# Kernel tuning notes

Hardware: AMD Instinct MI355X
Metric: run time of the kernel (lower is better)

## Reference

```python
"""One inference step of a 4-layer YOCO-style hybrid decoder trunk (prompt group + sample group, same weights).

Layer pattern (DEPTH=4): [A, A, B, B]. Every layer is a macaron block:
  x += 0.5 * SwiGLU1(rmsnorm(x));  x += mixer(rmsnorm(x));  x += 0.5 * SwiGLU2(rmsnorm(x))
Mixer A: short gated convolution  y = W_out( B * conv3( C * U ) ),  [B|C|U] = h @ W_in (one combined projection).
Mixer B: sliding-window (128) grouped-query attention with learned per-head sinks, partial rotary
  (first quarter of head dims, theta 5e5) and QK RMS-norm. The K/V of both B layers is ONE shared
  K/V computed once from the residual stream after the last A layer (incl. its channel mixers).

Inputs:
  x_prompt   (BATCH, SEQ, D_MODEL)            positions 0..SEQ-1
  x_sample   (DEC_BATCH, DEC_SEQ, D_MODEL)    positions PAST_LEN..PAST_LEN+DEC_SEQ-1
  state_conv (N_A, DEC_BATCH, CONV_W-1, D_MODEL)  last 2 conv-input rows (C*U) per A layer
  cache_k    (DEC_BATCH, W_BUF, N_KV_HEADS, HEAD_DIM)  shared window K (normed, rotated), positions PAST_LEN-W_BUF..PAST_LEN-1
  cache_v    (DEC_BATCH, W_BUF, N_KV_HEADS, HEAD_DIM)  shared window V
  + weights.
Output tuple:
  (y_prompt (BATCH, SEQ, D_MODEL),
   y_sample (DEC_BATCH, DEC_SEQ, D_MODEL),
   new_state_conv_prompt (N_A, BATCH, CONV_W-1, D_MODEL),
   new_cache_k_prompt (BATCH, W_BUF, N_KV_HEADS, HEAD_DIM),
   new_cache_v_prompt (BATCH, W_BUF, N_KV_HEADS, HEAD_DIM),
   new_state_conv_sample (N_A, DEC_BATCH, CONV_W-1, D_MODEL),
   new_cache_k_sample (DEC_BATCH, W_BUF, N_KV_HEADS, HEAD_DIM),
   new_cache_v_sample (DEC_BATCH, W_BUF, N_KV_HEADS, HEAD_DIM))
"""
import math
import jax, jax.numpy as jnp
from jax import lax

D_MODEL = 1024
BATCH = 2
SEQ = 8192
DEPTH = 4
DEC_BATCH = 128
DEC_SEQ = 1
PAST_LEN = 8192

N_A = DEPTH // 2
N_B = DEPTH - N_A
CONV_W = 3
N_HEADS = 16
N_KV_HEADS = 4
HEAD_DIM = D_MODEL // N_HEADS
GROUP = N_HEADS // N_KV_HEADS
ROT_DIM = HEAD_DIM // 4
ROPE_THETA = 500000.0
WINDOW = 128
BLOCK = 128
D_FF = 2816
EPS = 1e-6
W_BUF = min(WINDOW, PAST_LEN)


def _rmsnorm(x, g):
    xf = x.astype(jnp.float32)
    y = xf * lax.rsqrt(jnp.mean(xf * xf, axis=-1, keepdims=True) + EPS)
    return (y * g.astype(jnp.float32)).astype(x.dtype)


def _swiglu(h, w_gate, w_up, w_down):
    return (jax.nn.silu(h @ w_gate) * (h @ w_up)) @ w_down


def _rope(x, pos):
    half = ROT_DIM // 2
    inv_freq = ROPE_THETA ** (-jnp.arange(0, ROT_DIM, 2, dtype=jnp.float32) / ROT_DIM)
    ang = pos.astype(jnp.float32)[:, None] * inv_freq[None, :]
    cos = jnp.cos(ang)[:, None, :]
    sin = jnp.sin(ang)[:, None, :]
    xr = x[..., :ROT_DIM].astype(jnp.float32)
    x1, x2 = xr[..., :half], xr[..., half:]
    rot = jnp.concatenate([x1 * cos - x2 * sin, x2 * cos + x1 * sin], axis=-1)
    return jnp.concatenate([rot.astype(x.dtype), x[..., ROT_DIM:]], axis=-1)


def _short_conv_mixer(h, conv_state, w_in, w_conv, w_out):
    S = h.shape[1]
    b, c, u = jnp.split(h @ w_in, 3, axis=-1)
    cu = c * u
    ext = jnp.concatenate([conv_state.astype(cu.dtype), cu], axis=1)
    conv = sum(w_conv[j] * ext[:, j:j + S] for j in range(CONV_W))
    y = (b * conv) @ w_out
    return y, ext[:, -(CONV_W - 1):]


def _shared_kv(x, pos, g_kv, w_kv, g_knorm):
    B, S, _ = x.shape
    kv = _rmsnorm(x, g_kv) @ w_kv
    k, v = jnp.split(kv, 2, axis=-1)
    k = k.reshape(B, S, N_KV_HEADS, HEAD_DIM)
    v = v.reshape(B, S, N_KV_HEADS, HEAD_DIM)
    k = _rope(_rmsnorm(k, g_knorm), pos)
    return k, v


def _queries(h, pos, w_q, g_qnorm):
    B, S, _ = h.shape
    q = (h @ w_q).reshape(B, S, N_HEADS, HEAD_DIM)
    return _rope(_rmsnorm(q, g_qnorm), pos)


def _sink_weights(s, valid, sinks):
    sk = sinks.astype(jnp.float32).reshape(N_KV_HEADS, GROUP)[:, :, None, None]
    s = jnp.where(valid, s, -jnp.inf)
    m = jnp.maximum(jnp.max(s, axis=-1, keepdims=True), sk)
    p = jnp.exp(s - m)
    return p / (jnp.sum(p, axis=-1, keepdims=True) + jnp.exp(sk - m))


def _banded_window_attention(q, k, v, sinks):
    B, S, _, _ = q.shape
    nblk = S // BLOCK
    qb = q.reshape(B, nblk, BLOCK, N_KV_HEADS, GROUP, HEAD_DIM)
    kb = k.reshape(B, nblk, BLOCK, N_KV_HEADS, HEAD_DIM)
    vb = v.reshape(B, nblk, BLOCK, N_KV_HEADS, HEAD_DIM)
    kk = jnp.concatenate([jnp.concatenate([jnp.zeros_like(kb[:, :1]), kb[:, :-1]], axis=1), kb], axis=2)
    vv = jnp.concatenate([jnp.concatenate([jnp.zeros_like(vb[:, :1]), vb[:, :-1]], axis=1), vb], axis=2)
    s = jnp.einsum('bnqhgd,bnshd->bnhgqs', qb, kk).astype(jnp.float32) * (1.0 / math.sqrt(HEAD_DIM))
    qi = jnp.arange(BLOCK)[:, None] + BLOCK
    kj = jnp.arange(2 * BLOCK)[None, :]
    rel = qi - kj
    band = (rel >= 0) & (rel < WINDOW)
    kpos = (jnp.arange(nblk)[:, None, None] - 1) * BLOCK + kj[None]
    valid = (band[None] & (kpos >= 0))[None, :, None, None]
    w = _sink_weights(s, valid, sinks)
    o = jnp.einsum('bnhgqs,bnshd->bnqhgd', w.astype(v.dtype), vv)
    return o.reshape(B, S, N_HEADS * HEAD_DIM)


def _cached_window_attention(q, k_new, v_new, cache_k, cache_v, sinks):
    Bd, Sd, _, _ = q.shape
    kk = jnp.concatenate([cache_k.astype(k_new.dtype), k_new], axis=1)
    vv = jnp.concatenate([cache_v.astype(v_new.dtype), v_new], axis=1)
    qg = q.reshape(Bd, Sd, N_KV_HEADS, GROUP, HEAD_DIM)
    s = jnp.einsum('bqhgd,bshd->bhgqs', qg, kk).astype(jnp.float32) * (1.0 / math.sqrt(HEAD_DIM))
    qpos = PAST_LEN + jnp.arange(Sd)
    kpos = jnp.concatenate([PAST_LEN - W_BUF + jnp.arange(W_BUF), PAST_LEN + jnp.arange(Sd)])
    rel = qpos[:, None] - kpos[None, :]
    valid = ((rel >= 0) & (rel < WINDOW))[None, None, None]
    w = _sink_weights(s, valid, sinks)
    o = jnp.einsum('bhgqs,bshd->bqhgd', w.astype(vv.dtype), vv)
    return o.reshape(Bd, Sd, N_HEADS * HEAD_DIM)


def _trunk(x, pos, conv_in, cache_k, cache_v,
           g_ffn1, w_ffn1_gate, w_ffn1_up, w_ffn1_down, g_mix,
           g_ffn2, w_ffn2_gate, w_ffn2_up, w_ffn2_down,
           w_in_a, conv_w, w_out_a, g_kv, w_kv, g_knorm,
           w_q, g_qnorm, sinks, w_o):
    new_conv = []
    k = v = None
    for i in range(DEPTH):
        if i == N_A:
            k, v = _shared_kv(x, pos, g_kv, w_kv, g_knorm)
        x = x + 0.5 * _swiglu(_rmsnorm(x, g_ffn1[i]), w_ffn1_gate[i], w_ffn1_up[i], w_ffn1_down[i])
        h = _rmsnorm(x, g_mix[i])
        if i < N_A:
            y, st = _short_conv_mixer(h, conv_in[i], w_in_a[i], conv_w[i], w_out_a[i])
            new_conv.append(st)
        else:
            j = i - N_A
            q = _queries(h, pos, w_q[j], g_qnorm[j])
            if cache_k is None:
                o = _banded_window_attention(q, k, v, sinks[j])
            else:
                o = _cached_window_attention(q, k, v, cache_k, cache_v, sinks[j])
            y = o @ w_o[j]
        x = x + y
        x = x + 0.5 * _swiglu(_rmsnorm(x, g_ffn2[i]), w_ffn2_gate[i], w_ffn2_up[i], w_ffn2_down[i])
    if cache_k is None:
        kb, vb = k[:, -W_BUF:], v[:, -W_BUF:]
    else:
        kb = jnp.concatenate([cache_k.astype(k.dtype), k], axis=1)[:, -W_BUF:]
        vb = jnp.concatenate([cache_v.astype(v.dtype), v], axis=1)[:, -W_BUF:]
    return x, jnp.stack(new_conv), kb, vb


def setup_inputs(seed: int = 0) -> dict:
    key = jax.random.key(seed)
    ks = jax.random.split(key, 24)

    def nrm(k, shape, scale):
        return jax.random.normal(k, shape, jnp.float32) * scale

    HKV = N_KV_HEADS * HEAD_DIM
    HQ = N_HEADS * HEAD_DIM
    return {
        "x_prompt": nrm(ks[0], (BATCH, SEQ, D_MODEL), 1.0),
        "x_sample": nrm(ks[1], (DEC_BATCH, DEC_SEQ, D_MODEL), 1.0),
        "state_conv": nrm(ks[2], (N_A, DEC_BATCH, CONV_W - 1, D_MODEL), 1.0),
        "cache_k": nrm(ks[3], (DEC_BATCH, W_BUF, N_KV_HEADS, HEAD_DIM), 1.0),
        "cache_v": nrm(ks[4], (DEC_BATCH, W_BUF, N_KV_HEADS, HEAD_DIM), 1.0),
        "g_ffn1": 1.0 + nrm(ks[5], (DEPTH, D_MODEL), 0.02),
        "w_ffn1_gate": nrm(ks[6], (DEPTH, D_MODEL, D_FF), D_MODEL ** -0.5),
        "w_ffn1_up": nrm(ks[7], (DEPTH, D_MODEL, D_FF), D_MODEL ** -0.5),
        "w_ffn1_down": nrm(ks[8], (DEPTH, D_FF, D_MODEL), D_FF ** -0.5),
        "g_mix": 1.0 + nrm(ks[9], (DEPTH, D_MODEL), 0.02),
        "g_ffn2": 1.0 + nrm(ks[10], (DEPTH, D_MODEL), 0.02),
        "w_ffn2_gate": nrm(ks[11], (DEPTH, D_MODEL, D_FF), D_MODEL ** -0.5),
        "w_ffn2_up": nrm(ks[12], (DEPTH, D_MODEL, D_FF), D_MODEL ** -0.5),
        "w_ffn2_down": nrm(ks[13], (DEPTH, D_FF, D_MODEL), D_FF ** -0.5),
        "w_in_a": nrm(ks[14], (N_A, D_MODEL, 3 * D_MODEL), D_MODEL ** -0.5),
        "conv_w": nrm(ks[15], (N_A, CONV_W, D_MODEL), CONV_W ** -0.5),
        "w_out_a": nrm(ks[16], (N_A, D_MODEL, D_MODEL), D_MODEL ** -0.5),
        "g_kv": 1.0 + nrm(ks[17], (D_MODEL,), 0.02),
        "w_kv": nrm(ks[18], (D_MODEL, 2 * HKV), D_MODEL ** -0.5),
        "g_knorm": 1.0 + nrm(ks[19], (HEAD_DIM,), 0.02),
        "w_q": nrm(ks[20], (N_B, D_MODEL, HQ), D_MODEL ** -0.5),
        "g_qnorm": 1.0 + nrm(ks[21], (N_B, HEAD_DIM), 0.02),
        "sinks": nrm(ks[22], (N_B, N_HEADS), 1.0),
        "w_o": nrm(ks[23], (N_B, HQ, D_MODEL), HQ ** -0.5),
    }


def reference(x_prompt, x_sample, state_conv, cache_k, cache_v,
              g_ffn1, w_ffn1_gate, w_ffn1_up, w_ffn1_down, g_mix,
              g_ffn2, w_ffn2_gate, w_ffn2_up, w_ffn2_down,
              w_in_a, conv_w, w_out_a, g_kv, w_kv, g_knorm,
              w_q, g_qnorm, sinks, w_o):
    weights = (g_ffn1, w_ffn1_gate, w_ffn1_up, w_ffn1_down, g_mix,
               g_ffn2, w_ffn2_gate, w_ffn2_up, w_ffn2_down,
               w_in_a, conv_w, w_out_a, g_kv, w_kv, g_knorm,
               w_q, g_qnorm, sinks, w_o)
    pos_p = jnp.arange(SEQ, dtype=jnp.int32)
    conv0 = jnp.zeros((N_A, x_prompt.shape[0], CONV_W - 1, D_MODEL), x_prompt.dtype)
    y_prompt, conv_p, k_p, v_p = _trunk(x_prompt, pos_p, conv0, None, None, *weights)
    pos_s = PAST_LEN + jnp.arange(x_sample.shape[1], dtype=jnp.int32)
    y_sample, conv_s, k_s, v_s = _trunk(x_sample, pos_s, state_conv, cache_k, cache_v, *weights)
    return (y_prompt, y_sample, conv_p, k_p, v_p, conv_s, k_s, v_s)
```

## Files before the change

kernel.hip:

```cpp
#include <hip/hip_runtime.h>
#include <hip/hip_cooperative_groups.h>
#include <cstdio>
#include <cstdint>
namespace cg = cooperative_groups;
#define N_LAUNCH_PER_PHASE 0
namespace pg8 {
#define PG8_LAS __attribute__((address_space(3)))
typedef unsigned short bf16_t;
typedef short bf16x8 __attribute__((ext_vector_type(8)));
typedef float f32x4 __attribute__((ext_vector_type(4)));
typedef unsigned u32x4 __attribute__((ext_vector_type(4)));
constexpr int BM = 256, BK = 64, HALF = 128, HTB = HALF * BK * 2  , STAGE_BYTES = 8 * HTB, NXCD = 8, WGM = 8;

__host__ __device__ __forceinline__ int lds_byte(int r, int c) { const int st = (r >> 4) * 2 + (c >> 5), rr = r & 15, cc = c & 31, ob = rr * 64 + cc * 2; return st * 1024 + (ob ^ (((ob >> 9) & 1) << 5)); }
__host__ __device__ __forceinline__ void stage_rc(int b, int& R, int& C) { const int st = b / 1024, sb = b % 1024, swz = sb ^ (((sb >> 9) & 1) << 5); R = (st >> 1) * 16 + swz / 64; C = (st & 1) * 32 + (swz % 64) / 2; }
__host__ __device__ __forceinline__ int perm32(int rho) { const int n = rho >> 4, i = rho & 15; return 8 * (i >> 2) + 4 * n + (i & 3); }

struct Unit { int pm, pn; };
struct Gemm { const bf16_t* A; const bf16_t* Bt; int M, N, K; };

struct StaticOrder {
    int nM, nN, nwg, G, c;
    __host__ __device__ void init(int M, int N, int G_, int c_) { nM = M / BM; nN = N / BM; nwg = nM * nN; G = G_; c = c_; }
    __host__ __device__ bool next(int i, Unit& u) const {
        const long L = (long)i * G + c; if (L >= nwg) return false;
        int wgid = (int)L; { const int q = nwg / NXCD, r = nwg % NXCD, xcd = wgid % NXCD, off = wgid / NXCD; wgid = (xcd < r ? xcd * (q + 1) : r * (q + 1) + (xcd - r) * q) + off; }
        const int nig = WGM * nN, gid = wgid / nig, fm = gid * WGM, gsz = (nM - fm) < WGM ? (nM - fm) : WGM;
        u.pm = fm + ((wgid % nig) % gsz); u.pn = (wgid % nig) / gsz; return true;
    }
    __device__ __forceinline__ void a_ready(const Unit&) const {}
    __device__ __forceinline__ void done(const Unit&) const {}
};

__device__ __forceinline__ unsigned cvt_pk_bf16(float lo, float hi) { unsigned r; asm volatile("v_cvt_pk_bf16_f32 %0, %1, %2" : "=v"(r) : "v"(lo), "v"(hi)); return r; }
typedef unsigned u32x2 __attribute__((ext_vector_type(2)));
constexpr int ROWS_REAL = 16512, ROWS_PROMPT = 16384, DM = 1024, DFF = 2816;
__device__ __forceinline__ float row_rstd(const float* ssq, int row) { return __builtin_amdgcn_rsqf(ssq[row] * (1.0f / 1024.0f) + 1e-6f); }
__device__ __forceinline__ float silu_mul(float g, float u) { return g * __builtin_amdgcn_rcpf(1.0f + __expf(-g)) * u; }

struct EpiSwiGLU {
    static constexpr bool PERM = true, AFTER_DRAIN = false;
    bf16_t* H; const float* ssq;
    __device__ __forceinline__ void operator()(const f32x4 (&acc)[2][2][4][2], const Unit& u, int wr, int wc, int fr, int fq) const {
        const int row0 = u.pm * BM + wr * 64 + fr, col0 = u.pn * 128 + wc * 32 + 8 * fq;
#pragma unroll
        for (int ai = 0; ai < 2; ++ai)
#pragma unroll
            for (int m = 0; m < 4; ++m) {
                const int row = row0 + ai * HALF + m * 16; const float r = row_rstd(ssq, row);
                const f32x4 g0 = acc[ai][0][m][0] * r, g1 = acc[ai][0][m][1] * r, u0 = acc[ai][1][m][0] * r, u1 = acc[ai][1][m][1] * r;
                u32x4 w;
                w.x = cvt_pk_bf16(silu_mul(g0[0], u0[0]), silu_mul(g0[1], u0[1])); w.y = cvt_pk_bf16(silu_mul(g0[2], u0[2]), silu_mul(g0[3], u0[3]));
                w.z = cvt_pk_bf16(silu_mul(g1[0], u1[0]), silu_mul(g1[1], u1[1])); w.w = cvt_pk_bf16(silu_mul(g1[2], u1[2]), silu_mul(g1[3], u1[3]));
                *(u32x4*)(H + (size_t)row * DFF + col0) = w;
            }
    }
};

struct EpiResid {
    static constexpr bool PERM = false, AFTER_DRAIN = false;
    float* X; bf16_t* XB; float* ssq_next; float scale;
    __device__ __forceinline__ void operator()(const f32x4 (&acc)[2][2][4][2], const Unit& u, int wr, int wc, int fr, int fq) const {
        const int row0 = u.pm * BM + wr * 64 + fr, col0 = u.pn * BM + wc * 32 + 4 * fq;
#pragma unroll
        for (int ai = 0; ai < 2; ++ai) {
            if (u.pm * BM + ai * HALF >= ROWS_REAL) continue;
#pragma unroll
            for (int m = 0; m < 4; ++m) {
                const int row = row0 + ai * HALF + m * 16; float ss = 0.f;
#pragma unroll
                for (int bj = 0; bj < 2; ++bj)
#pragma unroll
                    for (int n = 0; n < 2; ++n) {
                        const size_t off = (size_t)row * DM + col0 + bj * HALF + n * 16;
                        f32x4 x = *(const f32x4*)(X + off); x = x + acc[ai][bj][m][n] * scale; *(f32x4*)(X + off) = x;
                        u32x2 w; w.x = cvt_pk_bf16(x[0], x[1]); w.y = cvt_pk_bf16(x[2], x[3]); *(u32x2*)(XB + off) = w;
                        ss += (x[0] * x[0] + x[1] * x[1]) + (x[2] * x[2] + x[3] * x[3]);
                    }
                ss += __shfl_xor(ss, 16); ss += __shfl_xor(ss, 32);
                if (fq == 0) __hip_atomic_fetch_add(ssq_next + row, ss, __ATOMIC_RELAXED, __HIP_MEMORY_SCOPE_AGENT);
            }
        }
    }
};

struct EpiInProj {
    static constexpr bool PERM = true, AFTER_DRAIN = false;
    bf16_t* CU; bf16_t* BZ; const float* ssq;
    __device__ __forceinline__ void operator()(const f32x4 (&acc)[2][2][4][2], const Unit& u, int wr, int wc, int fr, int fq) const {
        const int row0 = u.pm * BM + wr * 64 + fr;
#pragma unroll
        for (int ai = 0; ai < 2; ++ai)
#pragma unroll
            for (int m = 0; m < 4; ++m) {
                const int row = row0 + ai * HALF + m * 16; const float r = row_rstd(ssq, row);
                if (u.pn < 8) {
                    const float r2 = r * r; const f32x4 p0 = acc[ai][0][m][0] * acc[ai][1][m][0] * r2, p1 = acc[ai][0][m][1] * acc[ai][1][m][1] * r2;
                    u32x4 w; w.x = cvt_pk_bf16(p0[0], p0[1]); w.y = cvt_pk_bf16(p0[2], p0[3]); w.z = cvt_pk_bf16(p1[0], p1[1]); w.w = cvt_pk_bf16(p1[2], p1[3]);
                    *(u32x4*)(CU + (size_t)row * DM + u.pn * 128 + wc * 32 + 8 * fq) = w;
                } else {
#pragma unroll
                    for (int bj = 0; bj < 2; ++bj) {
                        const f32x4 p0 = acc[ai][bj][m][0] * r, p1 = acc[ai][bj][m][1] * r;
                        u32x4 w; w.x = cvt_pk_bf16(p0[0], p0[1]); w.y = cvt_pk_bf16(p0[2], p0[3]); w.z = cvt_pk_bf16(p1[0], p1[1]); w.w = cvt_pk_bf16(p1[2], p1[3]);
                        *(u32x4*)(BZ + (size_t)row * DM + (u.pn - 8) * BM + bj * HALF + wc * 32 + 8 * fq) = w;
                    }
                }
            }
    }
};

__device__ __forceinline__ void head_norm_rope(f32x4 (&v)[2][2], const f32x4 (&g)[2][2], int pos, int fq) {
    float ss = 0.f;
#pragma unroll
    for (int bj = 0; bj < 2; ++bj)
#pragma unroll
        for (int n = 0; n < 2; ++n) ss += (v[bj][n][0] * v[bj][n][0] + v[bj][n][1] * v[bj][n][1]) + (v[bj][n][2] * v[bj][n][2] + v[bj][n][3] * v[bj][n][3]);
    ss += __shfl_xor(ss, 16); ss += __shfl_xor(ss, 32);
    const float hr = __builtin_amdgcn_rsqf(ss * (1.0f / 64.0f) + 1e-6f);
#pragma unroll
    for (int bj = 0; bj < 2; ++bj)
#pragma unroll
        for (int n = 0; n < 2; ++n) v[bj][n] = v[bj][n] * hr * g[bj][n];
    const f32x4 x = v[0][0]; f32x4 o;
    const bool lo = (fq & 1) == 0;
    const float f0 = lo ? 1.0f : 0.001414213562373095f, f1 = lo ? 0.19392274474868576f : 0.0002742481756762073f;
    const float f2 = lo ? 0.03760603093086393f : 5.318295896944988e-05f, f3 = lo ? 0.007292664737217109f : 1.031338537721246e-05f;
    const float fr4[4] = {f0, f1, f2, f3};
#pragma unroll
    for (int e = 0; e < 4; ++e) {
        const float partner = __shfl_xor(x[e], 32);
        const float ang = (float)pos * fr4[e];
        double rev = (double)ang * 0.15915494309189535; rev -= __builtin_floor(rev);
        const float rv = (float)rev; const float s = __builtin_amdgcn_sinf(rv), c = __builtin_amdgcn_cosf(rv);
        o[e] = (fq < 2) ? (x[e] * c - partner * s) : (x[e] * c + partner * s);
    }
    v[0][0] = o;
}
__device__ __forceinline__ int row_pos(int row) { return row < ROWS_PROMPT ? (row & 8191) : 8192; }

struct EpiQ {
    static constexpr bool PERM = false, AFTER_DRAIN = false;
    bf16_t* Qb; const float* ssq; const float* gq;
    __device__ __forceinline__ void operator()(const f32x4 (&acc)[2][2][4][2], const Unit& u, int wr, int wc, int fr, int fq) const {
        const int row0 = u.pm * BM + wr * 64 + fr; const int colh = u.pn * BM + 64 * wc + 4 * fq;
        f32x4 g[2][2];
#pragma unroll
        for (int bj = 0; bj < 2; ++bj)
#pragma unroll
            for (int n = 0; n < 2; ++n) g[bj][n] = *(const f32x4*)(gq + 32 * bj + 16 * n + 4 * fq);
#pragma unroll
        for (int ai = 0; ai < 2; ++ai)
#pragma unroll
            for (int m = 0; m < 4; ++m) {
                const int row = row0 + ai * HALF + m * 16; const float r = row_rstd(ssq, row);
                f32x4 v[2][2];
#pragma unroll
                for (int bj = 0; bj < 2; ++bj)
#pragma unroll
                    for (int n = 0; n < 2; ++n) v[bj][n] = acc[ai][bj][m][n] * r;
                head_norm_rope(v, g, row_pos(row), fq);
#pragma unroll
                for (int bj = 0; bj < 2; ++bj)
#pragma unroll
                    for (int n = 0; n < 2; ++n) { const f32x4 x = v[bj][n] * 0.125f; u32x2 w; w.x = cvt_pk_bf16(x[0], x[1]); w.y = cvt_pk_bf16(x[2], x[3]);
                        *(u32x2*)(Qb + (size_t)row * DM + colh + 32 * bj + 16 * n) = w; }
            }
    }
};

struct EpiKV {
    static constexpr bool PERM = false, AFTER_DRAIN = false;
    bf16_t* Kb; bf16_t* Vt; const float* ssq; const float* gk; float* ckp; float* cvp; float* cks; float* cvs;
    __device__ __forceinline__ void operator()(const f32x4 (&acc)[2][2][4][2], const Unit& u, int wr, int wc, int fr, int fq) const {
        const int row0 = u.pm * BM + wr * 64 + fr; const int colh = 64 * wc + 4 * fq; const bool isk = (u.pn == 0);
        f32x4 g[2][2];
#pragma unroll
        for (int bj = 0; bj < 2; ++bj)
#pragma unroll
            for (int n = 0; n < 2; ++n) g[bj][n] = *(const f32x4*)(gk + 32 * bj + 16 * n + 4 * fq);
#pragma unroll
        for (int ai = 0; ai < 2; ++ai) {
            if (u.pm * BM + ai * HALF >= ROWS_REAL) continue;
#pragma unroll
            for (int m = 0; m < 4; ++m) {
                const int row = row0 + ai * HALF + m * 16; const float r = row_rstd(ssq, row);
                f32x4 v[2][2];
#pragma unroll
                for (int bj = 0; bj < 2; ++bj)
#pragma unroll
                    for (int n = 0; n < 2; ++n) v[bj][n] = acc[ai][bj][m][n] * r;
                if (isk) head_norm_rope(v, g, row_pos(row), fq);
                float* cache = nullptr;
                if (row >= ROWS_PROMPT) cache = (isk ? cks : cvs) + ((size_t)(row - ROWS_PROMPT) * 128 + 127) * 256;
                else { const int t = row & 8191, b = row >> 13; if (t >= 8192 - 128) cache = (isk ? ckp : cvp) + ((size_t)b * 128 + (t - (8192 - 128))) * 256; }
#pragma unroll
                for (int bj = 0; bj < 2; ++bj)
#pragma unroll
                    for (int n = 0; n < 2; ++n) {
                        const f32x4 x = v[bj][n]; const int c = colh + 32 * bj + 16 * n;
                        if (cache) *(f32x4*)(cache + c) = x;
                        if (row < ROWS_PROMPT) {
                            if (isk) { u32x2 w; w.x = cvt_pk_bf16(x[0], x[1]); w.y = cvt_pk_bf16(x[2], x[3]); *(u32x2*)(Kb + (size_t)row * 256 + c) = w; }
                            else { const int t = row & 8191, b = row >> 13; const int d = 4 * fq + 32 * bj + 16 * n;
                                bf16_t* vp = Vt + ((size_t)(b * 4 + wc) * 64 + d) * 8192 + t;
                                const unsigned w0 = cvt_pk_bf16(x[0], x[1]), w1 = cvt_pk_bf16(x[2], x[3]);
                                vp[0] = (bf16_t)(w0 & 0xffffu); vp[8192] = (bf16_t)(w0 >> 16); vp[2 * 8192] = (bf16_t)(w1 & 0xffffu); vp[3 * 8192] = (bf16_t)(w1 >> 16); }
                        }
                    }
            }
        }
    }
};
template <class Epi, class Sched, bool ALIGN_EPI = false, bool SP2 = false>
__device__ __forceinline__ void gemm_phase(const int tid, PG8_LAS unsigned char* lds, const Gemm g, const Sched& S, const Epi& E) {
    const int wid = __builtin_amdgcn_readfirstlane(tid >> 6), lane = tid & 63, wr = wid >> 2, wc = wid & 3, fr = lane & 15, fq = lane >> 4;
    const int K = g.K, nt = K / BK;
    unsigned voffA[2], voffB[2];
#pragma unroll
    for (int i = 0; i < 2; ++i) { int R, C; stage_rc(tid * 16 + i * 8192, R, C); const int Rb = Epi::PERM ? ((R & ~31) + perm32(R & 31)) : R;
        voffA[i] = (unsigned)(R * K + C) * 2u; voffB[i] = (unsigned)(Rb * K + C) * 2u; }
    const size_t kstep = (size_t)(BK * 2);
    const size_t hstep = (size_t)HALF * K * 2;
    const size_t tstep = 2 * hstep;
    const unsigned ldsw = (unsigned)wid * 1024u;
    const int aoff = lds_byte(wr * 64 + fr, fq * 8), boff = lds_byte(wc * 32 + fr, fq * 8);
#define PG8_SA(b, h) (((b) * 2 + (h)) * HTB)
#define PG8_SB(b, h) ((4 + (b) * 2 + (h)) * HTB)
#define PG8_STAGE(bufoff, gbase, voff) do { _Pragma("unroll") for (int _i = 0; _i < 2; ++_i) \
        __builtin_amdgcn_global_load_lds((const unsigned*)((const char*)(gbase) + (voff)[_i]), (PG8_LAS unsigned*)(lds + (bufoff) + ldsw + _i * 8192), 16, 0, 0); } while (0)
#define PG8_LDA(dst, b, h) do { _Pragma("unroll") for (int m = 0; m < 4; ++m) _Pragma("unroll") for (int k = 0; k < 2; ++k) dst[m][k] = *(const PG8_LAS bf16x8*)(lds + PG8_SA(b, h) + aoff + m * 2048 + k * 1024); } while (0)
#define PG8_LDB(dst, b, h) do { _Pragma("unroll") for (int n = 0; n < 2; ++n) _Pragma("unroll") for (int k = 0; k < 2; ++k) dst[n][k] = *(const PG8_LAS bf16x8*)(lds + PG8_SB(b, h) + boff + n * 2048 + k * 1024); } while (0)
#define PG8_MMA(ai, bj, At, Bt) do { __builtin_amdgcn_s_setprio(1); _Pragma("unroll") for (int m = 0; m < 4; ++m) _Pragma("unroll") for (int n = 0; n < 2; ++n) _Pragma("unroll") for (int k = 0; k < 2; ++k) \
        acc[ai][bj][m][n] = __builtin_amdgcn_mfma_f32_16x16x32_bf16(Bt[n][k], At[m][k], acc[ai][bj][m][n], 0, 0, 0); __builtin_amdgcn_s_setprio(0); } while (0)
#define PG8_WAIT_V(n) asm volatile("s_waitcnt vmcnt(" #n ")" ::: "memory")
#define PG8_WAIT_L(n) asm volatile("s_waitcnt lgkmcnt(" #n ")" ::: "memory")
#define PG8_BAR __builtin_amdgcn_s_barrier()
#define PG8_SCHED __builtin_amdgcn_sched_barrier(0)
    Unit cur, nxt; int ui = 0;
    if (!S.next(0, cur)) return;
    f32x4 acc[2][2][4][2];
#pragma unroll
    for (int a = 0; a < 2; ++a)
#pragma unroll
        for (int b = 0; b < 2; ++b)
#pragma unroll
            for (int m = 0; m < 4; ++m)
#pragma unroll
                for (int n = 0; n < 2; ++n) acc[a][b][m][n] = (f32x4){0.f, 0.f, 0.f, 0.f};
    bf16x8 At[4][2], B0[2][2], B1[2][2];
    const char* cA = (const char*)g.A + (size_t)cur.pm * tstep; const char* cB = (const char*)g.Bt + (size_t)cur.pn * tstep;
    S.a_ready(cur);
    if constexpr (SP2) {
        PG8_STAGE(PG8_SB(0, 0), cB, voffB); PG8_STAGE(PG8_SB(0, 1), cB + hstep, voffB); PG8_STAGE(PG8_SA(0, 0), cA, voffA); PG8_STAGE(PG8_SA(0, 1), cA + hstep, voffA);
        if (wr == 1) PG8_BAR;
        PG8_WAIT_V(2); PG8_BAR;
        PG8_STAGE(PG8_SB(1, 0), cB + kstep, voffB); PG8_STAGE(PG8_SA(1, 0), cA + kstep, voffA); PG8_STAGE(PG8_SB(1, 1), cB + hstep + kstep, voffB);
        PG8_WAIT_V(6); PG8_BAR;
    } else {
        PG8_STAGE(PG8_SB(0, 0), cB, voffB); PG8_STAGE(PG8_SA(0, 0), cA, voffA); PG8_STAGE(PG8_SB(0, 1), cB + hstep, voffB); PG8_STAGE(PG8_SA(0, 1), cA + hstep, voffA);
        if (wr == 1) PG8_BAR;
        PG8_WAIT_V(4); PG8_BAR;
        PG8_STAGE(PG8_SB(1, 0), cB + kstep, voffB); PG8_STAGE(PG8_SA(1, 0), cA + kstep, voffA); PG8_STAGE(PG8_SB(1, 1), cB + hstep + kstep, voffB);
        PG8_WAIT_V(6); PG8_BAR;
    }
// ... 349 lines not shown
}
__device__ __forceinline__ void xcd_barrier_complete(unsigned* bar, unsigned x, unsigned& nloc, unsigned& nx) {
    const unsigned G = gridDim.x * gridDim.y * gridDim.z;
    unsigned sum, cnt, mine, sp = 0u;
    for (;;) {
        sum = 0u; cnt = 0u; mine = 0u;
#pragma unroll
        for (unsigned j = 0; j < 16; ++j) { const unsigned c = xb_ld(&bar[XB_XCNT(j)]); sum += c; cnt += (c > 0u) ? 1u : 0u; mine = (j == x) ? c : mine; }
        if (sum == G) break;
        __builtin_amdgcn_s_sleep(1);
        if ((++sp & 255u) == 0u) { if (xb_ld(&bar[XB_TMO])) break; if (sp > XB_SPIN_CAP) { atomicAdd(&bar[XB_TMO], 1u); break; } }
    }
    nloc = mine > 0u ? mine : 1u; nx = cnt > 0u ? cnt : 1u;
}

__device__ __forceinline__ void xcd_barrier(const XcdBarrier& b) {
    asm volatile("s_waitcnt vmcnt(0)" ::: "memory");
    __syncthreads();
    if (threadIdx.x == 0) {
        unsigned* bar = b.bar;
        __builtin_amdgcn_s_waitcnt(0);
        unsigned nloc = b.st[0], nx = b.st[1];
        if (nloc == 0u) { xcd_barrier_complete(bar, b.x, nloc, nx); b.st[0] = nloc; b.st[1] = nx; }
        const unsigned old = xb_add(&bar[XB_XSUB(b.x)], 1u);
        const unsigned gen = old / nloc;
        if (old + 1u == (gen + 1u) * nloc) {
            __builtin_amdgcn_fence(__ATOMIC_RELEASE, "agent");
            asm volatile("s_waitcnt vmcnt(0)" ::: "memory");
            const unsigned og = xb_add(&bar[XB_TOP], 1u);
            const unsigned tg = og / nx;
            if (og + 1u == (tg + 1u) * nx) xb_add(&bar[XB_TOPGEN], 1u);
            else XB_SPIN(xb_ld(&bar[XB_TOPGEN]) == tg, bar);
            __builtin_amdgcn_fence(__ATOMIC_ACQUIRE, "agent");
            xb_add(&bar[XB_XGEN(b.x)], 1u);
            asm volatile("s_waitcnt vmcnt(0)" ::: "memory");
        } else {
            XB_SPIN(xb_ld(&bar[XB_XGEN(b.x)]) == gen, bar);
            __builtin_amdgcn_fence(__ATOMIC_ACQUIRE, "agent");
            asm volatile("s_waitcnt vmcnt(0)" ::: "memory");
        }
    }
    __syncthreads();
}

#ifndef KMASK
#define KMASK 511
#endif
constexpr int NSTEPS = 30;
template <class Epi>
__device__ __forceinline__ void run_gemm(int tid, int bid, int G, LAS unsigned char* lds, const bf16* A, const bf16* Bt, int M, int N, int K, const Epi& E) {
    pg8::Gemm g{A, Bt, M, N, K}; pg8::StaticOrder S; S.init(M, N, G, bid);
    pg8::gemm_phase<Epi, pg8::StaticOrder, true, true>(tid, lds, g, S, E);
}
__global__ void __launch_bounds__(NTHREADS, 2) yoco_fwd(Args a) {
    extern __shared__ __attribute__((aligned(16))) unsigned char lds_raw[];
    LAS unsigned char* lds = (LAS unsigned char*)lds_raw;
    cg::grid_group grid = cg::this_grid();
    const int ph_hi = a.ph_hi;
    if (threadIdx.x < 64) ((volatile LAS unsigned*)(lds + 131072))[threadIdx.x] = 0u;
    __syncthreads();
    XcdBarrier bar; bar.bar = (unsigned*)(a.ws + WS_BAR); bar.x = 0; bar.st = (volatile LAS unsigned*)(lds + MISC_OFF);
    if (a.ph_lo > 0) bar = xcd_barrier_post((unsigned*)(a.ws + WS_BAR), (volatile LAS unsigned*)(lds + MISC_OFF));
    for (int s = a.ph_lo; s < ph_hi; ++s) {
        ArgsP ap = (ArgsP)__builtin_amdgcn_kernarg_segment_ptr(); asm volatile("" : "+s"(ap));
        int tid = threadIdx.x; asm volatile("" : "+v"(tid));
        int bid = blockIdx.x, G = gridDim.x; asm volatile("" : "+s"(bid), "+s"(G));
        const int lane = tid & 63, wave = __builtin_amdgcn_readfirstlane(tid >> 6);
        const int gw = bid * NWAVES + wave, ngw = G * NWAVES, gt = bid * NTHREADS + tid, ngt = G * NTHREADS;
        unsigned char* ws = ap->ws;
        float* ssq = (float*)(ws + WS_SSQ); float* X = ap->out; bf16* XB = (bf16*)(ws + WS_XB); bf16* H = (bf16*)(ws + WS_H);
        bf16* CUQ = (bf16*)(ws + WS_H); bf16* BZO = (bf16*)(ws + WS_H + SZ_ACT);
        int kind, l = 0, f = 0;
        if (s == 0) kind = 0;
        else if (s == 15) kind = 9;
        else { const int r = (s < 15) ? s - 1 : s - 2; l = r / 7; const int jj = r % 7;
            if (jj == 0) { kind = 1; f = 0; } else if (jj == 1) { kind = 2; f = 0; } else if (jj == 5) { kind = 1; f = 1; } else if (jj == 6) { kind = 2; f = 1; }
            else kind = (l < 2 ? 3 : 6) + (jj - 2); }
        if (kind == 0) { if (bid == 0) for (int i = tid; i < XCD_BAR_WORDS; i += NTHREADS) __hip_atomic_store((unsigned*)(ws + WS_BAR) + i, 0u, RLX_AGENT); }
        if (kind == 0 && (KMASK & 1)) prologue(ap, lds, gw, ngw, lane, wave);
        else if (kind == 1 && (KMASK & 2)) {
            pg8::EpiSwiGLU E{H, ssq + (size_t)(3 * l + 2 * f) * MPAD};
            run_gemm(tid, bid, G, lds, XB, (const bf16*)(ws + WS_WGU + (size_t)(2 * l + f) * SZ_WGU), MPAD, 2 * FF, D, E);
        } else if (kind == 2 && (KMASK & 4)) {
            pg8::EpiResid E{X, XB, ssq + (size_t)(3 * l + 2 * f + 1) * MPAD, 0.5f};
            run_gemm(tid, bid, G, lds, H, (const bf16*)(ws + WS_WD + (size_t)(2 * l + f) * SZ_WD), MPAD, D, FF, E);
        } else if (kind == 3 && (KMASK & 8)) {
            pg8::EpiInProj E{CUQ, BZO, ssq + (size_t)(3 * l + 1) * MPAD};
            run_gemm(tid, bid, G, lds, XB, (const bf16*)(ws + WS_WIN + (size_t)l * 3 * D * D * 2), MPAD, 3 * D, D, E);
        } else if (kind == 4 && (KMASK & 16)) conv_phase(ap, l, gt, ngt);
        else if ((kind == 5 || kind == 8) && (KMASK & 32)) {
            pg8::EpiResid E{X, XB, ssq + (size_t)(3 * l + 2) * MPAD, 1.0f};
            const bf16* Bt = (kind == 5) ? (const bf16*)(ws + WS_WOUT + (size_t)l * D * D * 2) : (const bf16*)(ws + WS_WO + (size_t)(l - 2) * D * D * 2);
            run_gemm(tid, bid, G, lds, BZO, Bt, MPAD, D, D, E);
        } else if (kind == 6 && (KMASK & 64)) {
            pg8::EpiQ E{CUQ, ssq + (size_t)(3 * l + 1) * MPAD, ap->in[I_GQN] + (l - 2) * 64};
            run_gemm(tid, bid, G, lds, XB, (const bf16*)(ws + WS_WQ + (size_t)(l - 2) * D * D * 2), MPAD, D, D, E);
        } else if (kind == 7 && (KMASK & 128)) attn_phase(ap, l - 2, lds, tid, lane, wave, bid, G);
        else if (kind == 9 && (KMASK & 256)) {
            pg8::EpiKV E{(bf16*)(ws + WS_KB), (bf16*)(ws + WS_VT), ssq + (size_t)6 * MPAD, ap->in[I_GKN], ap->out + O_KP, ap->out + O_VP, ap->out + O_KS, ap->out + O_VS};
            run_gemm(tid, bid, G, lds, XB, (const bf16*)(ws + WS_WKV), MPAD, 512, D, E);
        }
        if (s + 1 < ph_hi) { if (s == 0) { grid.sync(); bar = xcd_barrier_post((unsigned*)(ws + WS_BAR), (volatile LAS unsigned*)(lds + MISC_OFF)); } else xcd_barrier(bar); }
    }
}

extern "C" void kernel_launch(void* const* d_in, const int* in_sizes, int n_in, void* d_out, int out_size, void* d_ws, size_t ws_size, hipStream_t stream) {
    static int grid = 0;
    if (grid == 0) {
        if (n_in != N_IN || (size_t)out_size != O_END || ws_size < WS_END) { fprintf(stderr, "kernel_launch: unexpected shapes: n_in %d out %d ws %zu (need %zu)\n", n_in, out_size, ws_size, (size_t)WS_END); grid = -1; return; }
        int dev = 0, cus = 0, per_cu = 0;
        hipGetDevice(&dev); hipDeviceGetAttribute(&cus, hipDeviceAttributeMultiprocessorCount, dev);
        if (hipFuncSetAttribute((const void*)yoco_fwd, hipFuncAttributeMaxDynamicSharedMemorySize, LDS_BYTES) != hipSuccess) { fprintf(stderr, "kernel_launch: hipFuncSetAttribute failed\n"); grid = -1; return; }
        if (hipOccupancyMaxActiveBlocksPerMultiprocessor(&per_cu, (const void*)yoco_fwd, NTHREADS, LDS_BYTES) != hipSuccess || per_cu < 1) { fprintf(stderr, "kernel_launch: occupancy query says %d\n", per_cu); per_cu = 1; }
        (void)hipGetLastError();
        grid = cus * 1;
    }
    if (grid < 0) return;
    Args a{};
    for (int i = 0; i < N_IN; ++i) a.in[i] = (const float*)d_in[i];
    a.out = (float*)d_out; a.ws = (unsigned char*)d_ws;
#if N_LAUNCH_PER_PHASE
    for (int s = 0; s < NSTEPS; ++s) { a.ph_lo = s; a.ph_hi = s + 1; hipLaunchKernelGGL(yoco_fwd, dim3(grid), dim3(NTHREADS), LDS_BYTES, stream, a); }
#else
    a.ph_lo = 0; a.ph_hi = NSTEPS;
    void* args[] = {&a};
    hipError_t e = hipLaunchCooperativeKernel((const void*)yoco_fwd, dim3(grid), dim3(NTHREADS), args, LDS_BYTES, stream);
    if (e != hipSuccess) fprintf(stderr, "kernel_launch: cooperative launch failed: %s (grid %d)\n", hipGetErrorString(e), grid);
#endif
}
```

Measured before the change: 4.089 ms.

## Split sample-batch rows out of big GEMM tiles into split-K skinny GEMM

The 128 decode rows were previously padded into a full 256-row tile of every tiled GEMM (M=MPAD). Now the tiled GEMM covers only the prompt rows (MP), and the sample rows go through a separate split-K MFMA routine. Each workgroup's 8 waves split K, reduce partials in LDS, and apply the same epilogue per row. The epilogues are refactored into per-row functions so both paths share them. This removes the wasted padded-tile work, at the cost of extra LDS syncs and uncoalesced direct global weight reads in the skinny path.

```diff
diff --git a/kernel.hip b/kernel.hip
--- a/kernel.hip
+++ b/kernel.hip
@@ -33,6 +33,11 @@
 };
 
 __device__ __forceinline__ unsigned cvt_pk_bf16(float lo, float hi) { unsigned r; asm volatile("v_cvt_pk_bf16_f32 %0, %1, %2" : "=v"(r) : "v"(lo), "v"(hi)); return r; }
+#define PG8_EPI_CALL __device__ __forceinline__ void operator()(const f32x4 (&acc)[2][2][4][2], const Unit& u, int wr, int wc, int fr, int fq) const { \
+        const int row0 = u.pm * BM + wr * 64 + fr; \
+        _Pragma("unroll") for (int ai = 0; ai < 2; ++ai) _Pragma("unroll") for (int m = 0; m < 4; ++m) { \
+            const f32x4 v[2][2] = {{acc[ai][0][m][0], acc[ai][0][m][1]}, {acc[ai][1][m][0], acc[ai][1][m][1]}}; \
+            row(row0 + ai * HALF + m * 16, v, u.pn, wc, fr, fq); } }
 typedef unsigned u32x2 __attribute__((ext_vector_type(2)));
 constexpr int ROWS_REAL = 16512, ROWS_PROMPT = 16384, DM = 1024, DFF = 2816;
 __device__ __forceinline__ float row_rstd(const float* ssq, int row) { return __builtin_amdgcn_rsqf(ssq[row] * (1.0f / 1024.0f) + 1e-6f); }
@@ -41,73 +46,56 @@
 struct EpiSwiGLU {
     static constexpr bool PERM = true, AFTER_DRAIN = false;
     bf16_t* H; const float* ssq;
-    __device__ __forceinline__ void operator()(const f32x4 (&acc)[2][2][4][2], const Unit& u, int wr, int wc, int fr, int fq) const {
-        const int row0 = u.pm * BM + wr * 64 + fr, col0 = u.pn * 128 + wc * 32 + 8 * fq;
-#pragma unroll
-        for (int ai = 0; ai < 2; ++ai)
-#pragma unroll
-            for (int m = 0; m < 4; ++m) {
-                const int row = row0 + ai * HALF + m * 16; const float r = row_rstd(ssq, row);
-                const f32x4 g0 = acc[ai][0][m][0] * r, g1 = acc[ai][0][m][1] * r, u0 = acc[ai][1][m][0] * r, u1 = acc[ai][1][m][1] * r;
-                u32x4 w;
-                w.x = cvt_pk_bf16(silu_mul(g0[0], u0[0]), silu_mul(g0[1], u0[1])); w.y = cvt_pk_bf16(silu_mul(g0[2], u0[2]), silu_mul(g0[3], u0[3]));
-                w.z = cvt_pk_bf16(silu_mul(g1[0], u1[0]), silu_mul(g1[1], u1[1])); w.w = cvt_pk_bf16(silu_mul(g1[2], u1[2]), silu_mul(g1[3], u1[3]));
-                *(u32x4*)(H + (size_t)row * DFF + col0) = w;
-            }
-    }
+    __device__ __forceinline__ void row(const int row, const f32x4 (&v)[2][2], int pn, int wc, int fr, int fq) const {
+        const float r = row_rstd(ssq, row);
+        const f32x4 g0 = v[0][0] * r, g1 = v[0][1] * r, u0 = v[1][0] * r, u1 = v[1][1] * r;
+        u32x4 w;
+        w.x = cvt_pk_bf16(silu_mul(g0[0], u0[0]), silu_mul(g0[1], u0[1])); w.y = cvt_pk_bf16(silu_mul(g0[2], u0[2]), silu_mul(g0[3], u0[3]));
+        w.z = cvt_pk_bf16(silu_mul(g1[0], u1[0]), silu_mul(g1[1], u1[1])); w.w = cvt_pk_bf16(silu_mul(g1[2], u1[2]), silu_mul(g1[3], u1[3]));
+        *(u32x4*)(H + (size_t)row * DFF + pn * 128 + wc * 32 + 8 * fq) = w;
+    }
+    PG8_EPI_CALL
 };
 
 struct EpiResid {
     static constexpr bool PERM = false, AFTER_DRAIN = false;
     float* X; bf16_t* XB; float* ssq_next; float scale;
-    __device__ __forceinline__ void operator()(const f32x4 (&acc)[2][2][4][2], const Unit& u, int wr, int wc, int fr, int fq) const {
-        const int row0 = u.pm * BM + wr * 64 + fr, col0 = u.pn * BM + wc * 32 + 4 * fq;
-#pragma unroll
-        for (int ai = 0; ai < 2; ++ai) {
-            if (u.pm * BM + ai * HALF >= ROWS_REAL) continue;
-#pragma unroll
-            for (int m = 0; m < 4; ++m) {
-                const int row = row0 + ai * HALF + m * 16; float ss = 0.f;
-#pragma unroll
-                for (int bj = 0; bj < 2; ++bj)
-#pragma unroll
-                    for (int n = 0; n < 2; ++n) {
-                        const size_t off = (size_t)row * DM + col0 + bj * HALF + n * 16;
-                        f32x4 x = *(const f32x4*)(X + off); x = x + acc[ai][bj][m][n] * scale; *(f32x4*)(X + off) = x;
-                        u32x2 w; w.x = cvt_pk_bf16(x[0], x[1]); w.y = cvt_pk_bf16(x[2], x[3]); *(u32x2*)(XB + off) = w;
-                        ss += (x[0] * x[0] + x[1] * x[1]) + (x[2] * x[2] + x[3] * x[3]);
-                    }
-                ss += __shfl_xor(ss, 16); ss += __shfl_xor(ss, 32);
-                if (fq == 0) __hip_atomic_fetch_add(ssq_next + row, ss, __ATOMIC_RELAXED, __HIP_MEMORY_SCOPE_AGENT);
+    __device__ __forceinline__ void row(const int row, const f32x4 (&v)[2][2], int pn, int wc, int fr, int fq) const {
+        const int col0 = pn * BM + wc * 32 + 4 * fq; float ss = 0.f;
+#pragma unroll
+        for (int bj = 0; bj < 2; ++bj)
+#pragma unroll
+            for (int n = 0; n < 2; ++n) {
+                const size_t off = (size_t)row * DM + col0 + bj * HALF + n * 16;
+                f32x4 x = *(const f32x4*)(X + off); x = x + v[bj][n] * scale; *(f32x4*)(X + off) = x;
+                u32x2 w; w.x = cvt_pk_bf16(x[0], x[1]); w.y = cvt_pk_bf16(x[2], x[3]); *(u32x2*)(XB + off) = w;
+                ss += (x[0] * x[0] + x[1] * x[1]) + (x[2] * x[2] + x[3] * x[3]);
             }
-        }
-    }
+        ss += __shfl_xor(ss, 16); ss += __shfl_xor(ss, 32);
+        if (fq == 0) __hip_atomic_fetch_add(ssq_next + row, ss, __ATOMIC_RELAXED, __HIP_MEMORY_SCOPE_AGENT);
+    }
+    PG8_EPI_CALL
 };
 
 struct EpiInProj {
     static constexpr bool PERM = true, AFTER_DRAIN = false;
     bf16_t* CU; bf16_t* BZ; const float* ssq;
-    __device__ __forceinline__ void operator()(const f32x4 (&acc)[2][2][4][2], const Unit& u, int wr, int wc, int fr, int fq) const {
-        const int row0 = u.pm * BM + wr * 64 + fr;
-#pragma unroll
-        for (int ai = 0; ai < 2; ++ai)
-#pragma unroll
-            for (int m = 0; m < 4; ++m) {
-                const int row = row0 + ai * HALF + m * 16; const float r = row_rstd(ssq, row);
-                if (u.pn < 8) {
-                    const float r2 = r * r; const f32x4 p0 = acc[ai][0][m][0] * acc[ai][1][m][0] * r2, p1 = acc[ai][0][m][1] * acc[ai][1][m][1] * r2;
-                    u32x4 w; w.x = cvt_pk_bf16(p0[0], p0[1]); w.y = cvt_pk_bf16(p0[2], p0[3]); w.z = cvt_pk_bf16(p1[0], p1[1]); w.w = cvt_pk_bf16(p1[2], p1[3]);
-                    *(u32x4*)(CU + (size_t)row * DM + u.pn * 128 + wc * 32 + 8 * fq) = w;
-                } else {
-#pragma unroll
-                    for (int bj = 0; bj < 2; ++bj) {
-                        const f32x4 p0 = acc[ai][bj][m][0] * r, p1 = acc[ai][bj][m][1] * r;
-                        u32x4 w; w.x = cvt_pk_bf16(p0[0], p0[1]); w.y = cvt_pk_bf16(p0[2], p0[3]); w.z = cvt_pk_bf16(p1[0], p1[1]); w.w = cvt_pk_bf16(p1[2], p1[3]);
-                        *(u32x4*)(BZ + (size_t)row * DM + (u.pn - 8) * BM + bj * HALF + wc * 32 + 8 * fq) = w;
-                    }
-                }
+    __device__ __forceinline__ void row(const int row, const f32x4 (&v)[2][2], int pn, int wc, int fr, int fq) const {
+        const float r = row_rstd(ssq, row);
+        if (pn < 8) {
+            const float r2 = r * r; const f32x4 p0 = v[0][0] * v[1][0] * r2, p1 = v[0][1] * v[1][1] * r2;
+            u32x4 w; w.x = cvt_pk_bf16(p0[0], p0[1]); w.y = cvt_pk_bf16(p0[2], p0[3]); w.z = cvt_pk_bf16(p1[0], p1[1]); w.w = cvt_pk_bf16(p1[2], p1[3]);
+            *(u32x4*)(CU + (size_t)row * DM + pn * 128 + wc * 32 + 8 * fq) = w;
+        } else {
+#pragma unroll
+            for (int bj = 0; bj < 2; ++bj) {
+                const f32x4 p0 = v[bj][0] * r, p1 = v[bj][1] * r;
+                u32x4 w; w.x = cvt_pk_bf16(p0[0], p0[1]); w.y = cvt_pk_bf16(p0[2], p0[3]); w.z = cvt_pk_bf16(p1[0], p1[1]); w.w = cvt_pk_bf16(p1[2], p1[3]);
+                *(u32x4*)(BZ + (size_t)row * DM + (pn - 8) * BM + bj * HALF + wc * 32 + 8 * fq) = w;
             }
-    }
+        }
+    }
+    PG8_EPI_CALL
 };
 
 __device__ __forceinline__ void head_norm_rope(f32x4 (&v)[2][2], const f32x4 (&g)[2][2], int pos, int fq) {
@@ -142,75 +130,53 @@
 struct EpiQ {
     static constexpr bool PERM = false, AFTER_DRAIN = false;
     bf16_t* Qb; const float* ssq; const float* gq;
-    __device__ __forceinline__ void operator()(const f32x4 (&acc)[2][2][4][2], const Unit& u, int wr, int wc, int fr, int fq) const {
-        const int row0 = u.pm * BM + wr * 64 + fr; const int colh = u.pn * BM + 64 * wc + 4 * fq;
-        f32x4 g[2][2];
+    __device__ __forceinline__ void row(const int row, const f32x4 (&vin)[2][2], int pn, int wc, int fr, int fq) const {
+        const int colh = pn * BM + 64 * wc + 4 * fq; const float r = row_rstd(ssq, row);
+        f32x4 g[2][2], v[2][2];
 #pragma unroll
         for (int bj = 0; bj < 2; ++bj)
 #pragma unroll
-            for (int n = 0; n < 2; ++n) g[bj][n] = *(const f32x4*)(gq + 32 * bj + 16 * n + 4 * fq);
-#pragma unroll
-        for (int ai = 0; ai < 2; ++ai)
-#pragma unroll
-            for (int m = 0; m < 4; ++m) {
-                const int row = row0 + ai * HALF + m * 16; const float r = row_rstd(ssq, row);
-                f32x4 v[2][2];
-#pragma unroll
-                for (int bj = 0; bj < 2; ++bj)
-#pragma unroll
-                    for (int n = 0; n < 2; ++n) v[bj][n] = acc[ai][bj][m][n] * r;
-                head_norm_rope(v, g, row_pos(row), fq);
-#pragma unroll
-                for (int bj = 0; bj < 2; ++bj)
-#pragma unroll
-                    for (int n = 0; n < 2; ++n) { const f32x4 x = v[bj][n] * 0.125f; u32x2 w; w.x = cvt_pk_bf16(x[0], x[1]); w.y = cvt_pk_bf16(x[2], x[3]);
-                        *(u32x2*)(Qb + (size_t)row * DM + colh + 32 * bj + 16 * n) = w; }
-            }
-    }
+            for (int n = 0; n < 2; ++n) { g[bj][n] = *(const f32x4*)(gq + 32 * bj + 16 * n + 4 * fq); v[bj][n] = vin[bj][n] * r; }
+        head_norm_rope(v, g, row_pos(row), fq);
+#pragma unroll
+        for (int bj = 0; bj < 2; ++bj)
+#pragma unroll
+            for (int n = 0; n < 2; ++n) { const f32x4 x = v[bj][n] * 0.125f; u32x2 w; w.x = cvt_pk_bf16(x[0], x[1]); w.y = cvt_pk_bf16(x[2], x[3]);
+                *(u32x2*)(Qb + (size_t)row * DM + colh + 32 * bj + 16 * n) = w; }
+    }
+    PG8_EPI_CALL
 };
 
 struct EpiKV {
     static constexpr bool PERM = false, AFTER_DRAIN = false;
     bf16_t* Kb; bf16_t* Vt; const float* ssq; const float* gk; float* ckp; float* cvp; float* cks; float* cvs;
-    __device__ __forceinline__ void operator()(const f32x4 (&acc)[2][2][4][2], const Unit& u, int wr, int wc, int fr, int fq) const {
-        const int row0 = u.pm * BM + wr * 64 + fr; const int colh = 64 * wc + 4 * fq; const bool isk = (u.pn == 0);
-        f32x4 g[2][2];
+    __device__ __forceinline__ void row(const int row, const f32x4 (&vin)[2][2], int pn, int wc, int fr, int fq) const {
+        const int colh = 64 * wc + 4 * fq; const bool isk = (pn == 0); const float r = row_rstd(ssq, row);
+        f32x4 g[2][2], v[2][2];
 #pragma unroll
         for (int bj = 0; bj < 2; ++bj)
 #pragma unroll
-            for (int n = 0; n < 2; ++n) g[bj][n] = *(const f32x4*)(gk + 32 * bj + 16 * n + 4 * fq);
-#pragma unroll
-        for (int ai = 0; ai < 2; ++ai) {
-            if (u.pm * BM + ai * HALF >= ROWS_REAL) continue;
-#pragma unroll
-            for (int m = 0; m < 4; ++m) {
-                const int row = row0 + ai * HALF + m * 16; const float r = row_rstd(ssq, row);
-                f32x4 v[2][2];
-#pragma unroll
-                for (int bj = 0; bj < 2; ++bj)
-#pragma unroll
-                    for (int n = 0; n < 2; ++n) v[bj][n] = acc[ai][bj][m][n] * r;
-                if (isk) head_norm_rope(v, g, row_pos(row), fq);
-                float* cache = nullptr;
-                if (row >= ROWS_PROMPT) cache = (isk ? cks : cvs) + ((size_t)(row - ROWS_PROMPT) * 128 + 127) * 256;
-                else { const int t = row & 8191, b = row >> 13; if (t >= 8192 - 128) cache = (isk ? ckp : cvp) + ((size_t)b * 128 + (t - (8192 - 128))) * 256; }
-#pragma unroll
-                for (int bj = 0; bj < 2; ++bj)
-#pragma unroll
-                    for (int n = 0; n < 2; ++n) {
-                        const f32x4 x = v[bj][n]; const int c = colh + 32 * bj + 16 * n;
-                        if (cache) *(f32x4*)(cache + c) = x;
-                        if (row < ROWS_PROMPT) {
-                            if (isk) { u32x2 w; w.x = cvt_pk_bf16(x[0], x[1]); w.y = cvt_pk_bf16(x[2], x[3]); *(u32x2*)(Kb + (size_t)row * 256 + c) = w; }
-                            else { const int t = row & 8191, b = row >> 13; const int d = 4 * fq + 32 * bj + 16 * n;
-                                bf16_t* vp = Vt + ((size_t)(b * 4 + wc) * 64 + d) * 8192 + t;
-                                const unsigned w0 = cvt_pk_bf16(x[0], x[1]), w1 = cvt_pk_bf16(x[2], x[3]);
-                                vp[0] = (bf16_t)(w0 & 0xffffu); vp[8192] = (bf16_t)(w0 >> 16); vp[2 * 8192] = (bf16_t)(w1 & 0xffffu); vp[3 * 8192] = (bf16_t)(w1 >> 16); }
-                        }
-                    }
+            for (int n = 0; n < 2; ++n) { g[bj][n] = *(const f32x4*)(gk + 32 * bj + 16 * n + 4 * fq); v[bj][n] = vin[bj][n] * r; }
+        if (isk) head_norm_rope(v, g, row_pos(row), fq);
+        float* cache = nullptr;
+        if (row >= ROWS_PROMPT) cache = (isk ? cks : cvs) + ((size_t)(row - ROWS_PROMPT) * 128 + 127) * 256;
+        else { const int t = row & 8191, b = row >> 13; if (t >= 8192 - 128) cache = (isk ? ckp : cvp) + ((size_t)b * 128 + (t - (8192 - 128))) * 256; }
+#pragma unroll
+        for (int bj = 0; bj < 2; ++bj)
+#pragma unroll
+            for (int n = 0; n < 2; ++n) {
+                const f32x4 x = v[bj][n]; const int c = colh + 32 * bj + 16 * n;
+                if (cache) *(f32x4*)(cache + c) = x;
+                if (row < ROWS_PROMPT) {
+                    if (isk) { u32x2 w; w.x = cvt_pk_bf16(x[0], x[1]); w.y = cvt_pk_bf16(x[2], x[3]); *(u32x2*)(Kb + (size_t)row * 256 + c) = w; }
+                    else { const int t = row & 8191, b = row >> 13; const int d = 4 * fq + 32 * bj + 16 * n;
+                        bf16_t* vp = Vt + ((size_t)(b * 4 + wc) * 64 + d) * 8192 + t;
+                        const unsigned w0 = cvt_pk_bf16(x[0], x[1]), w1 = cvt_pk_bf16(x[2], x[3]);
+                        vp[0] = (bf16_t)(w0 & 0xffffu); vp[8192] = (bf16_t)(w0 >> 16); vp[2 * 8192] = (bf16_t)(w1 & 0xffffu); vp[3 * 8192] = (bf16_t)(w1 >> 16); }
+                }
             }
-        }
-    }
+    }
+    PG8_EPI_CALL
 };
 template <class Epi, class Sched, bool ALIGN_EPI = false, bool SP2 = false>
 __device__ __forceinline__ void gemm_phase(const int tid, PG8_LAS unsigned char* lds, const Gemm g, const Sched& S, const Epi& E) {
@@ -666,6 +632,56 @@
     pg8::Gemm g{A, Bt, M, N, K}; pg8::StaticOrder S; S.init(M, N, G, bid);
     pg8::gemm_phase<Epi, pg8::StaticOrder, true, true>(tid, lds, g, S, E);
 }
+template <class Epi>
+__device__ __forceinline__ void sample_gemm(LAS unsigned char* lds, const bf16* A, const bf16* Bt, int N, int K, const Epi& E, int wg_first, int wg_count, int bid, int wave, int lane) {
+    if (bid < wg_first) return;
+    const int fr = lane & 15, fq = lane >> 4, ntasks = (N >> 8) * 32, kw = K >> 3;
+    LAS float* part = (LAS float*)lds;
+    for (int task = bid - wg_first; task < ntasks; task += wg_count) {
+        const int rg = task & 7, wc = (task >> 3) & 3, pn = task >> 5;
+        const bf16* ap = A + (size_t)(MP + 16 * rg + fr) * K + wave * kw + 8 * fq;
+        const bf16* bp[2][2];
+#pragma unroll
+        for (int bj = 0; bj < 2; ++bj)
+#pragma unroll
+            for (int n = 0; n < 2; ++n) { const int wrow = pn * 256 + bj * 128 + wc * 32 + (Epi::PERM ? (8 * (fr >> 2) + 4 * n + (fr & 3)) : (16 * n + fr));
+                bp[bj][n] = Bt + (size_t)wrow * K + wave * kw + 8 * fq; }
+        f32x4 acc[2][2];
+#pragma unroll
+        for (int bj = 0; bj < 2; ++bj)
+#pragma unroll
+            for (int n = 0; n < 2; ++n) acc[bj][n] = (f32x4){0.f, 0.f, 0.f, 0.f};
+#pragma unroll 4
+        for (int k = 0; k < kw; k += 32) {
+            const bf16x8 av = *(const bf16x8*)(ap + k);
+#pragma unroll
+            for (int bj = 0; bj < 2; ++bj)
+#pragma unroll
+                for (int n = 0; n < 2; ++n) acc[bj][n] = __builtin_amdgcn_mfma_f32_16x16x32_bf16(*(const bf16x8*)(bp[bj][n] + k), av, acc[bj][n], 0, 0, 0);
+        }
+#pragma unroll
+        for (int bj = 0; bj < 2; ++bj)
+#pragma unroll
+            for (int n = 0; n < 2; ++n)
+#pragma unroll
+                for (int e = 0; e < 4; ++e) part[(wave * 16 + bj * 8 + n * 4 + e) * 64 + lane] = acc[bj][n][e];
+        __syncthreads();
+        if (wave == 0) {
+            f32x4 v[2][2];
+#pragma unroll
+            for (int bj = 0; bj < 2; ++bj)
+#pragma unroll
+                for (int n = 0; n < 2; ++n)
+#pragma unroll
+                    for (int e = 0; e < 4; ++e) { float sacc = 0.f;
+#pragma unroll
+                        for (int w = 0; w < 8; ++w) sacc += part[(w * 16 + bj * 8 + n * 4 + e) * 64 + lane];
+                        v[bj][n][e] = sacc; }
+            E.row(MP + 16 * rg + fr, v, pn, wc, fr, fq);
+        }
+        __syncthreads();
+    }
+}
 __global__ void __launch_bounds__(NTHREADS, 2) yoco_fwd(Args a) {
     extern __shared__ __attribute__((aligned(16))) unsigned char lds_raw[];
     LAS unsigned char* lds = (LAS unsigned char*)lds_raw;
@@ -694,25 +710,35 @@
         if (kind == 0 && (KMASK & 1)) prologue(ap, lds, gw, ngw, lane, wave);
         else if (kind == 1 && (KMASK & 2)) {
             pg8::EpiSwiGLU E{H, ssq + (size_t)(3 * l + 2 * f) * MPAD};
-            run_gemm(tid, bid, G, lds, XB, (const bf16*)(ws + WS_WGU + (size_t)(2 * l + f) * SZ_WGU), MPAD, 2 * FF, D, E);
+            const bf16* Bt = (const bf16*)(ws + WS_WGU + (size_t)(2 * l + f) * SZ_WGU);
+            run_gemm(tid, bid, G, lds, XB, Bt, MP, 2 * FF, D, E);
+            sample_gemm(lds, XB, Bt, 2 * FF, D, E, G / 2, G - G / 2, bid, wave, lane);
         } else if (kind == 2 && (KMASK & 4)) {
             pg8::EpiResid E{X, XB, ssq + (size_t)(3 * l + 2 * f + 1) * MPAD, 0.5f};
-            run_gemm(tid, bid, G, lds, H, (const bf16*)(ws + WS_WD + (size_t)(2 * l + f) * SZ_WD), MPAD, D, FF, E);
+            const bf16* Bt = (const bf16*)(ws + WS_WD + (size_t)(2 * l + f) * SZ_WD);
+            run_gemm(tid, bid, G, lds, H, Bt, MP, D, FF, E);
+            sample_gemm(lds, H, Bt, D, FF, E, 0, G, bid, wave, lane);
         } else if (kind == 3 && (KMASK & 8)) {
             pg8::EpiInProj E{CUQ, BZO, ssq + (size_t)(3 * l + 1) * MPAD};
-            run_gemm(tid, bid, G, lds, XB, (const bf16*)(ws + WS_WIN + (size_t)l * 3 * D * D * 2), MPAD, 3 * D, D, E);
+            const bf16* Bt = (const bf16*)(ws + WS_WIN + (size_t)l * 3 * D * D * 2);
+            run_gemm(tid, bid, G, lds, XB, Bt, MP, 3 * D, D, E);
+            sample_gemm(lds, XB, Bt, 3 * D, D, E, 0, G, bid, wave, lane);
         } else if (kind == 4 && (KMASK & 16)) conv_phase(ap, l, gt, ngt);
         else if ((kind == 5 || kind == 8) && (KMASK & 32)) {
             pg8::EpiResid E{X, XB, ssq + (size_t)(3 * l + 2) * MPAD, 1.0f};
             const bf16* Bt = (kind == 5) ? (const bf16*)(ws + WS_WOUT + (size_t)l * D * D * 2) : (const bf16*)(ws + WS_WO + (size_t)(l - 2) * D * D * 2);
-            run_gemm(tid, bid, G, lds, BZO, Bt, MPAD, D, D, E);
+            run_gemm(tid, bid, G, lds, BZO, Bt, MP, D, D, E);
+            sample_gemm(lds, BZO, Bt, D, D, E, 0, G, bid, wave, lane);
         } else if (kind == 6 && (KMASK & 64)) {
             pg8::EpiQ E{CUQ, ssq + (size_t)(3 * l + 1) * MPAD, ap->in[I_GQN] + (l - 2) * 64};
-            run_gemm(tid, bid, G, lds, XB, (const bf16*)(ws + WS_WQ + (size_t)(l - 2) * D * D * 2), MPAD, D, D, E);
+            const bf16* Bt = (const bf16*)(ws + WS_WQ + (size_t)(l - 2) * D * D * 2);
+            run_gemm(tid, bid, G, lds, XB, Bt, MP, D, D, E);
+            sample_gemm(lds, XB, Bt, D, D, E, 0, G, bid, wave, lane);
         } else if (kind == 7 && (KMASK & 128)) attn_phase(ap, l - 2, lds, tid, lane, wave, bid, G);
         else if (kind == 9 && (KMASK & 256)) {
             pg8::EpiKV E{(bf16*)(ws + WS_KB), (bf16*)(ws + WS_VT), ssq + (size_t)6 * MPAD, ap->in[I_GKN], ap->out + O_KP, ap->out + O_VP, ap->out + O_KS, ap->out + O_VS};
-            run_gemm(tid, bid, G, lds, XB, (const bf16*)(ws + WS_WKV), MPAD, 512, D, E);
+            run_gemm(tid, bid, G, lds, XB, (const bf16*)(ws + WS_WKV), MP, 512, D, E);
+            sample_gemm(lds, XB, (const bf16*)(ws + WS_WKV), 512, D, E, G / 2, G - G / 2, bid, wave, lane);
         }
         if (s + 1 < ph_hi) { if (s == 0) { grid.sync(); bar = xcd_barrier_post((unsigned*)(ws + WS_BAR), (volatile LAS unsigned*)(lds + MISC_OFF)); } else xcd_barrier(bar); }
     }
```

New measurement: 3.748 ms. 8.3% less time.
